# Kernel tuning notes

Measured on AMD Instinct MI355X. Metric: run time of the kernel, lower is better.

The kernel has to match this reference:

```python
"""Hybrid bidirectional encoder trunk (2 layers) applied to two request groups with shared weights.

Layer 0 (even): macaron half-SwiGLU -> [Conformer conv module | Hyena-2 bidirectional long conv] as parallel
                channel groups (one combined input projection, one output projection) -> macaron half-SwiGLU.
Layer 1 (odd):  macaron half-SwiGLU -> windowed GQA (+-128 tokens, ALiBi, per-head sink logit) -> macaron half-SwiGLU.
Every sub-layer: RMSNorm pre-norm, adaLN shift/scale/gate from a per-sequence conditioning vector. Final RMSNorm.

Inputs:  x_prompt (BATCH, SEQ, D_MODEL), x_sample (DEC_BATCH, DEC_SEQ, D_MODEL),
         c_prompt (BATCH, D_MODEL), c_sample (DEC_BATCH, D_MODEL), weights.
Outputs: (y_prompt (BATCH, SEQ, D_MODEL), y_sample (DEC_BATCH, DEC_SEQ, D_MODEL)).
"""
import math
import jax, jax.numpy as jnp
from jax import lax
import numpy as np

D_MODEL = 1024
BATCH = 2
SEQ = 16384
DEPTH = 2
DEC_BATCH = 1
DEC_SEQ = 16384

N_EVEN = (DEPTH + 1) // 2
N_ODD = DEPTH // 2
N_SUB = 3
D_FF = 2816
EPS = 1e-6
D_A = D_MODEL // 2
CONV_W = 31
D_B = D_MODEL // 2
HY_ORDER = 2
HY_SHORT = 3
HY_EMB = 33
HY_BANDS = (HY_EMB - 1) // 2
HY_HIDDEN = 64
HY_FAST_PCT = 0.3
HY_SLOW_PCT = 1.5
HY_TARGET = 1e-2
D_AB_IN = 2 * D_A + (HY_ORDER + 1) * D_B
N_HEADS = 16
N_KV = 4
GROUP = N_HEADS // N_KV
HEAD_DIM = 64
WINDOW = 128
BLOCK = 128
NEG = -1e30


def rms_norm(x, g):
    xf = x.astype(jnp.float32)
    y = xf * lax.rsqrt(jnp.mean(xf * xf, axis=-1, keepdims=True) + EPS)
    return (y * g.astype(jnp.float32)).astype(x.dtype)


def layer_norm(x, g, b):
    xf = x.astype(jnp.float32)
    mu = jnp.mean(xf, axis=-1, keepdims=True)
    var = jnp.mean(jnp.square(xf - mu), axis=-1, keepdims=True)
    y = (xf - mu) * lax.rsqrt(var + EPS)
    return (y * g.astype(jnp.float32) + b.astype(jnp.float32)).astype(x.dtype)


def modulate(h, shift, scale):
    return h * (1 + scale[:, None, :]) + shift[:, None, :]


def swiglu(h, w_in, w_out):
    g, u = jnp.split(h @ w_in, 2, axis=-1)
    return (jax.nn.silu(g) * u) @ w_out


def depthwise_conv(x, w, b):
    pad = w.shape[0] // 2
    y = lax.conv_general_dilated(
        x, w[:, None, :].astype(x.dtype), window_strides=(1,), padding=[(pad, pad)],
        dimension_numbers=("NWC", "WIO", "NWC"), feature_group_count=x.shape[-1])
    return y + b.astype(x.dtype)


def hyena_filters_freq(L, w1, b1, w2, b2, w3, freq):
    """Implicit two-sided filters for positions 0..L-1, returned as rfft over length 2L: (L+1, ORDER, D_B)."""
    f32 = jnp.float32
    t = jnp.linspace(0.0, 1.0, L, dtype=f32)
    w = 2.0 * math.pi * jnp.arange(L, dtype=f32) / L
    bands = jnp.linspace(1e-4, HY_BANDS - 1, HY_BANDS, dtype=f32)
    fw = w[:, None] * bands[None, :]
    feats = jnp.concatenate([t[:, None], jnp.cos(fw), -jnp.sin(fw)], axis=-1)
    fr = freq.astype(f32)
    h = jnp.sin(fr * (feats @ w1.astype(f32) + b1.astype(f32)))
    h = jnp.sin(fr * (h @ w2.astype(f32) + b2.astype(f32)))
    h = (h @ w3.astype(f32)).reshape(L, 2, HY_ORDER, D_B)
    max_decay = math.log(HY_TARGET) / HY_FAST_PCT
    min_decay = math.log(HY_TARGET) / HY_SLOW_PCT
    deltas = jnp.abs(jnp.linspace(min_decay, max_decay, D_B, dtype=f32))
    h = h * jnp.exp(-t[:, None] * deltas[None, :])[:, None, None, :]
    fwd, bwd = h[:, 0], h[:, 1]
    k = jnp.concatenate([fwd, jnp.zeros((1, HY_ORDER, D_B), f32), bwd[1:][::-1]], axis=0)
    k = k * lax.rsqrt(jnp.sum(k * k, axis=0, keepdims=True) + EPS)
    return jnp.fft.rfft(k, axis=0)


def fft_long_conv(z, k_f, skip):
    L = z.shape[1]
    zf = z.astype(jnp.float32)
    y = jnp.fft.irfft(jnp.fft.rfft(zf, n=2 * L, axis=1) * k_f[None], n=2 * L, axis=1)[:, :L]
    return (y + zf * skip.astype(jnp.float32)).astype(z.dtype)


def conv_hyena_mixer(h, w_in, conv_w, conv_b, ln_g, ln_b, short_w, short_b,
                     hw1, hb1, hw2, hb2, hw3, hfreq, hskip, w_out):
    L = h.shape[1]
    proj = h @ w_in
    a, bp = proj[..., :2 * D_A], proj[..., 2 * D_A:]
    a = jax.nn.glu(a, axis=-1)
    a = jax.nn.silu(layer_norm(depthwise_conv(a, conv_w, conv_b), ln_g, ln_b))
    bp = depthwise_conv(bp, short_w, short_b)
    v, x1, x2 = jnp.split(bp, 3, axis=-1)
    k_f = hyena_filters_freq(L, hw1, hb1, hw2, hb2, hw3, hfreq)
    z = x1 * fft_long_conv(v, k_f[:, 0], hskip[0])
    z = x2 * fft_long_conv(z, k_f[:, 1], hskip[1])
    return jnp.concatenate([a, z], axis=-1) @ w_out


def alibi_slopes():
    return np.asarray([2.0 ** (-8.0 * (i + 1) / N_HEADS) for i in range(N_HEADS)], np.float32)


def window_attention(h, w_qkv, sink, w_out):
    B, L, _ = h.shape
    nb = L // BLOCK
    qkv = h @ w_qkv
    nq, nk = N_HEADS * HEAD_DIM, N_KV * HEAD_DIM
    q = qkv[..., :nq].reshape(B, nb, BLOCK, N_KV, GROUP, HEAD_DIM)
    k = qkv[..., nq:nq + nk].reshape(B, L, N_KV, HEAD_DIM)
    v = qkv[..., nq + nk:].reshape(B, L, N_KV, HEAD_DIM)

    def band(t):
        tp = jnp.pad(t, ((0, 0), (BLOCK, BLOCK), (0, 0), (0, 0))).reshape(B, nb + 2, BLOCK, N_KV, HEAD_DIM)
        return jnp.concatenate([tp[:, :-2], tp[:, 1:-1], tp[:, 2:]], axis=2)

    kb, vb = band(k), band(v)
    s = jnp.einsum("bnqkgd,bnskd->bnkgqs", q, kb).astype(jnp.float32) * (HEAD_DIM ** -0.5)
    qi = np.arange(BLOCK)[:, None]
    kj = np.arange(3 * BLOCK)[None, :]
    dist = kj - BLOCK - qi
    kpos = (np.arange(nb)[:, None, None] - 1) * BLOCK + kj[None]
    valid = (np.abs(dist)[None] <= WINDOW) & (kpos >= 0) & (kpos < L)
    slopes = jnp.asarray(alibi_slopes()).reshape(N_KV, GROUP)
    bias = -slopes[:, :, None, None] * jnp.asarray(np.abs(dist), jnp.float32)[None, None]
    s = jnp.where(jnp.asarray(valid)[None, :, None, None], s + bias[None, None], NEG)
    snk = sink.astype(jnp.float32).reshape(N_KV, GROUP)[None, None, :, :, None]
    m = jnp.maximum(jnp.max(s, axis=-1), snk)
    p = jnp.exp(s - m[..., None])
    denom = jnp.sum(p, axis=-1) + jnp.exp(snk - m)
    o = jnp.einsum("bnkgqs,bnskd->bnqkgd", p, vb.astype(jnp.float32))
    o = o / jnp.moveaxis(denom, 4, 2)[..., None]
    return o.reshape(B, L, N_HEADS * HEAD_DIM).astype(h.dtype) @ w_out


def trunk(x, c, ada_w, ada_b, norm_g, ffn_w_in, ffn_w_out, final_g,
          ab_w_in, conv_w, conv_b, conv_ln_g, conv_ln_b, hy_short_w, hy_short_b,
          hy_w1, hy_b1, hy_w2, hy_b2, hy_w3, hy_freq, hy_skip, ab_w_out,
          attn_w_qkv, attn_sink, attn_w_out):
    cs = jax.nn.silu(c)
    for i in range(DEPTH):
        mod = cs @ ada_w[i] + ada_b[i]
        sh1, sc1, g1, sh2, sc2, g2, sh3, sc3, g3 = jnp.split(mod, 3 * N_SUB, axis=-1)
        h = modulate(rms_norm(x, norm_g[i, 0]), sh1, sc1)
        x = x + 0.5 * g1[:, None, :] * swiglu(h, ffn_w_in[i, 0], ffn_w_out[i, 0])
        h = modulate(rms_norm(x, norm_g[i, 1]), sh2, sc2)
        j = i // 2
        if i % 2 == 0:
            y = conv_hyena_mixer(h, ab_w_in[j], conv_w[j], conv_b[j], conv_ln_g[j], conv_ln_b[j],
                                 hy_short_w[j], hy_short_b[j], hy_w1[j], hy_b1[j], hy_w2[j], hy_b2[j],
                                 hy_w3[j], hy_freq[j], hy_skip[j], ab_w_out[j])
        else:
            y = window_attention(h, attn_w_qkv[j], attn_sink[j], attn_w_out[j])
        x = x + g2[:, None, :] * y
        h = modulate(rms_norm(x, norm_g[i, 2]), sh3, sc3)
        x = x + 0.5 * g3[:, None, :] * swiglu(h, ffn_w_in[i, 1], ffn_w_out[i, 1])
    return rms_norm(x, final_g)


def setup_inputs(seed: int = 0) -> dict:
    key = jax.random.key(seed)
    ks = iter(jax.random.split(key, 40))
    f32 = jnp.float32

    def nrm(shape, scale):
        return jax.random.normal(next(ks), shape, f32) * scale

    D = D_MODEL
    return {
        "x_prompt": nrm((BATCH, SEQ, D), 1.0),
        "x_sample": nrm((DEC_BATCH, DEC_SEQ, D), 1.0),
        "c_prompt": nrm((BATCH, D), 1.0),
        "c_sample": nrm((DEC_BATCH, D), 1.0),
        "ada_w": nrm((DEPTH, D, 3 * N_SUB * D), 0.02),
        "ada_b": nrm((DEPTH, 3 * N_SUB * D), 0.02),
        "norm_g": 1.0 + nrm((DEPTH, N_SUB, D), 0.05),
        "ffn_w_in": nrm((DEPTH, 2, D, 2 * D_FF), D ** -0.5),
        "ffn_w_out": nrm((DEPTH, 2, D_FF, D), D_FF ** -0.5),
        "final_g": 1.0 + nrm((D,), 0.05),
        "ab_w_in": nrm((N_EVEN, D, D_AB_IN), D ** -0.5),
        "conv_w": nrm((N_EVEN, CONV_W, D_A), CONV_W ** -0.5),
        "conv_b": nrm((N_EVEN, D_A), 0.02),
        "conv_ln_g": 1.0 + nrm((N_EVEN, D_A), 0.05),
        "conv_ln_b": nrm((N_EVEN, D_A), 0.02),
        "hy_short_w": nrm((N_EVEN, HY_SHORT, (HY_ORDER + 1) * D_B), HY_SHORT ** -0.5),
        "hy_short_b": nrm((N_EVEN, (HY_ORDER + 1) * D_B), 0.02),
        "hy_w1": nrm((N_EVEN, HY_EMB, HY_HIDDEN), HY_EMB ** -0.5),
        "hy_b1": nrm((N_EVEN, HY_HIDDEN), 0.1),
        "hy_w2": nrm((N_EVEN, HY_HIDDEN, HY_HIDDEN), HY_HIDDEN ** -0.5),
        "hy_b2": nrm((N_EVEN, HY_HIDDEN), 0.1),
        "hy_w3": nrm((N_EVEN, HY_HIDDEN, 2 * HY_ORDER * D_B), HY_HIDDEN ** -0.5),
        "hy_freq": 1.0 + nrm((N_EVEN, HY_HIDDEN), 0.1),
        "hy_skip": nrm((N_EVEN, HY_ORDER, D_B), 0.1),
        "ab_w_out": nrm((N_EVEN, D_A + D_B, D), (D_A + D_B) ** -0.5),
        "attn_w_qkv": nrm((N_ODD, D, (N_HEADS + 2 * N_KV) * HEAD_DIM), D ** -0.5),
        "attn_sink": nrm((N_ODD, N_HEADS), 0.5),
        "attn_w_out": nrm((N_ODD, N_HEADS * HEAD_DIM, D), (N_HEADS * HEAD_DIM) ** -0.5),
    }


def reference(x_prompt, x_sample, c_prompt, c_sample, ada_w, ada_b, norm_g, ffn_w_in, ffn_w_out,
              final_g, ab_w_in, conv_w, conv_b, conv_ln_g, conv_ln_b, hy_short_w, hy_short_b,
              hy_w1, hy_b1, hy_w2, hy_b2, hy_w3, hy_freq, hy_skip, ab_w_out,
              attn_w_qkv, attn_sink, attn_w_out):
    y_prompt = trunk(x_prompt, c_prompt, ada_w, ada_b, norm_g, ffn_w_in, ffn_w_out, final_g,
                     ab_w_in, conv_w, conv_b, conv_ln_g, conv_ln_b, hy_short_w, hy_short_b,
                     hy_w1, hy_b1, hy_w2, hy_b2, hy_w3, hy_freq, hy_skip, ab_w_out,
                     attn_w_qkv, attn_sink, attn_w_out)
    y_sample = trunk(x_sample, c_sample, ada_w, ada_b, norm_g, ffn_w_in, ffn_w_out, final_g,
                     ab_w_in, conv_w, conv_b, conv_ln_g, conv_ln_b, hy_short_w, hy_short_b,
                     hy_w1, hy_b1, hy_w2, hy_b2, hy_w3, hy_freq, hy_skip, ab_w_out,
                     attn_w_qkv, attn_sink, attn_w_out)
    return (y_prompt, y_sample)
```

## Files before the change

### kernel.hip

```cpp
#include <hip/hip_runtime.h>
#include <hip/hip_cooperative_groups.h>
#include <cstdio>
namespace cg = cooperative_groups;

#ifndef PM
#define PM 0xffff
#endif
#define EN(b) ((PM >> (b)) & 1)
#ifndef RM
#define RM 0
#endif
#define REP(b) for (int rep_ = 0; rep_ < 1 + ((RM >> (b)) & 1); ++rep_)
#ifndef N_LAUNCH_MODE
#define N_LAUNCH_MODE 1
#endif

#define LAS __attribute__((address_space(3)))
typedef unsigned short bf16_t;
typedef short bf16x8 __attribute__((ext_vector_type(8)));
typedef float f32x4 __attribute__((ext_vector_type(4)));
typedef float f32x16 __attribute__((ext_vector_type(16)));
typedef unsigned u32x4 __attribute__((ext_vector_type(4)));
typedef unsigned u32x2 __attribute__((ext_vector_type(2)));
typedef __bf16 bf16x2v __attribute__((ext_vector_type(2)));
// ... 466 lines not shown
    }
}
__device__ void final_norm_phase(float* x, const float* g) {
    const int tid_ = opaque_tid(); const int lane = tid_ & 63, w = tid_ >> 6;
    f32x4 gg[4];
#pragma unroll
    for (int i = 0; i < 4; ++i) gg[i] = *(const f32x4*)(g + i * 256 + lane * 4);
    for (int row = blockIdx.x * 8 + w; row < T; row += gridDim.x * 8) {
        float* xr = x + (size_t)row * 1024;
        f32x4 v[4]; float ss = 0.f;
#pragma unroll
        for (int i = 0; i < 4; ++i) { v[i] = *(const f32x4*)(xr + i * 256 + lane * 4); ss += v[i][0] * v[i][0] + v[i][1] * v[i][1] + v[i][2] * v[i][2] + v[i][3] * v[i][3]; }
#pragma unroll
        for (int o = 32; o > 0; o >>= 1) ss += __shfl_xor(ss, o);
        const float rstd = rsqrtf(ss * (1.0f / 1024.0f) + EPS);
#pragma unroll
        for (int i = 0; i < 4; ++i) *(f32x4*)(xr + i * 256 + lane * 4) = v[i] * rstd * gg[i];
    }
}

__device__ void conva_phase(const Args& a, const bf16_t* pa, bf16_t* cat, LAS unsigned char* lds) {
    const int tid = opaque_tid(), lane = tid & 63, w = tid >> 6;
    LAS bf16_t* glu = (LAS bf16_t*)lds;
    LAS float* stage = (LAS float*)(lds + 94 * 512 * 2);
    const float* cw = a.in[11]; const float* cb = a.in[12]; const float* lg = a.in[13]; const float* lb = a.in[14];
    float wt[31];
#pragma unroll
    for (int j = 0; j < 31; ++j) wt[j] = cw[j * 512 + tid];
    const float bias = cb[tid];
    float lgv[8], lbv[8];
#pragma unroll
    for (int i = 0; i < 8; ++i) { lgv[i] = lg[lane + 64 * i]; lbv[i] = lb[lane + 64 * i]; }
    for (int tile = blockIdx.x; tile < 768; tile += gridDim.x) {
        const int seq = tile >> 8, t0 = (tile & 255) * 64;
        __syncthreads();
        for (int idx = tid; idx < 94 * 64; idx += 512) {
            const int r = idx >> 6, cc = idx & 63, t = t0 - 15 + r;
            u32x4 res = (u32x4){0u, 0u, 0u, 0u};
            if (t >= 0 && t < L) {
                const bf16_t* rp = pa + (size_t)(seq * L + t) * 1024 + cc * 8;
                const u32x4 x1 = *(const u32x4*)rp, x2 = *(const u32x4*)(rp + 512);
#pragma unroll
                for (int q = 0; q < 4; ++q) res[q] = pk_bf16(bf_lo(x1[q]) * fsigmoid(bf_lo(x2[q])), bf_hi(x1[q]) * fsigmoid(bf_hi(x2[q])));
            }
            *(LAS u32x4*)(glu + r * 512 + cc * 8) = res;
        }
        __syncthreads();
        for (int chunk = 0; chunk < 8; ++chunk) {
            float o[8];
#pragma unroll
            for (int tt = 0; tt < 8; ++tt) o[tt] = bias;
#pragma unroll
            for (int i = 0; i < 38; ++i) {
                const float x = bf2f(glu[(chunk * 8 + i) * 512 + tid]);
#pragma unroll
                for (int tt = 0; tt < 8; ++tt) { const int j = i - tt; if (j >= 0 && j < 31) o[tt] += wt[j] * x; }
            }
#pragma unroll
            for (int tt = 0; tt < 8; ++tt) stage[tt * 512 + tid] = o[tt];
            __syncthreads();
            {
                float v[8]; float s = 0.f;
#pragma unroll
                for (int i = 0; i < 8; ++i) { v[i] = stage[w * 512 + lane + 64 * i]; s += v[i]; }
#pragma unroll
                for (int of = 32; of > 0; of >>= 1) s += __shfl_xor(s, of);
                const float mean = s * (1.0f / 512.0f);
                float q = 0.f;
#pragma unroll
                for (int i = 0; i < 8; ++i) { const float d = v[i] - mean; q += d * d; }
#pragma unroll
                for (int of = 32; of > 0; of >>= 1) q += __shfl_xor(q, of);
                const float rstd = rsqrtf(q * (1.0f / 512.0f) + EPS);
                bf16_t* op = cat + (size_t)(seq * L + t0 + chunk * 8 + w) * 1024;
#pragma unroll
                for (int i = 0; i < 8; ++i) { const float y = (v[i] - mean) * rstd * lgv[i] + lbv[i]; op[lane + 64 * i] = f2bf(y * fsigmoid(y)); }
            }
            __syncthreads();
        }
    }
    __syncthreads();
}

typedef float cf2 __attribute__((ext_vector_type(2)));
__device__ __forceinline__ cf2 mk2(float x, float y) { cf2 r; r.x = x; r.y = y; return r; }
__device__ __forceinline__ int fphys(int i) { return i + ((i >> 6) << 2); }
__device__ __forceinline__ cf2 cmul(cf2 a, cf2 b) { return mk2(a.x * b.x - a.y * b.y, a.x * b.y + a.y * b.x); }
template <bool INV> __device__ __forceinline__ void bf4(cf2& a, cf2& b, cf2& c, cf2& d) {
    const cf2 t0 = mk2(a.x + c.x, a.y + c.y), t1 = mk2(a.x - c.x, a.y - c.y), t2 = mk2(b.x + d.x, b.y + d.y);
    const cf2 e = mk2(b.x - d.x, b.y - d.y);
    const cf2 t3 = INV ? mk2(-e.y, e.x) : mk2(e.y, -e.x);
    a = mk2(t0.x + t2.x, t0.y + t2.y); b = mk2(t1.x + t3.x, t1.y + t3.y);
    c = mk2(t0.x - t2.x, t0.y - t2.y); d = mk2(t1.x - t3.x, t1.y - t3.y);
}
template <bool INV, int K16> __device__ __forceinline__ cf2 c16() {
    constexpr float cs[10] = {1.0f, 0.92387953251128674f, 0.70710678118654752f, 0.38268343236508977f, 0.0f, -0.38268343236508977f, -0.70710678118654752f, -0.92387953251128674f, -1.0f, -0.92387953251128674f};
    constexpr float sn[10] = {0.0f, 0.38268343236508977f, 0.70710678118654752f, 0.92387953251128674f, 1.0f, 0.92387953251128674f, 0.70710678118654752f, 0.38268343236508977f, 0.0f, -0.38268343236508977f};
    return mk2(cs[K16], INV ? sn[K16] : -sn[K16]);
}
template <bool INV, int J> __device__ __forceinline__ void tw16(cf2& x1, cf2& x2, cf2& x3) {
    if (J > 0) { x1 = cmul(x1, c16<INV, J>()); x2 = cmul(x2, c16<INV, 2 * J>()); x3 = cmul(x3, c16<INV, 3 * J>()); }
}
template <bool INV, int LOGQ> __device__ __forceinline__ void r16_pass(LAS cf2* F, int tid) {
    constexpr int Q = 1 << LOGQ;
#pragma unroll 1
    for (int bi = 0; bi < 2; ++bi) {
        const int b = tid + 512 * bi, pos = b & (Q - 1), grp = b >> LOGQ, base = (grp << (LOGQ + 4)) + pos;
        cf2 x[16];
        constexpr int PSTR = (Q >= 64) ? (Q + (Q >> 4)) : Q;
        LAS cf2* Fp = F + fphys(base);
#pragma unroll
        for (int r = 0; r < 16; ++r) x[r] = Fp[r * PSTR];
        int posv = pos; asm volatile("" : "+v"(posv));
        const float rev = (float)posv * (1.0f / (float)(16 * Q));
        const float sn = __builtin_amdgcn_sinf(rev), cs = __builtin_amdgcn_cosf(rev);
        const cf2 w1 = mk2(cs, INV ? sn : -sn);
        const cf2 w2 = cmul(w1, w1), w3 = cmul(w2, w1), w4 = cmul(w2, w2), w8 = cmul(w4, w4), w12 = cmul(w8, w4);
        if (!INV) {
#pragma unroll
            for (int j = 0; j < 4; ++j) {
                bf4<false>(x[j], x[j + 4], x[j + 8], x[j + 12]);
                x[j + 4] = cmul(x[j + 4], w1); x[j + 8] = cmul(x[j + 8], w2); x[j + 12] = cmul(x[j + 12], w3);
            }
            tw16<false, 1>(x[5], x[9], x[13]); tw16<false, 2>(x[6], x[10], x[14]); tw16<false, 3>(x[7], x[11], x[15]);
#pragma unroll
            for (int r = 0; r < 4; ++r) {
                bf4<false>(x[4 * r], x[4 * r + 1], x[4 * r + 2], x[4 * r + 3]);
                x[4 * r + 1] = cmul(x[4 * r + 1], w4); x[4 * r + 2] = cmul(x[4 * r + 2], w8); x[4 * r + 3] = cmul(x[4 * r + 3], w12);
            }
        } else {
#pragma unroll
            for (int r = 0; r < 4; ++r) {
                x[4 * r + 1] = cmul(x[4 * r + 1], w4); x[4 * r + 2] = cmul(x[4 * r + 2], w8); x[4 * r + 3] = cmul(x[4 * r + 3], w12);
                bf4<true>(x[4 * r], x[4 * r + 1], x[4 * r + 2], x[4 * r + 3]);
            }
            tw16<true, 1>(x[5], x[9], x[13]); tw16<true, 2>(x[6], x[10], x[14]); tw16<true, 3>(x[7], x[11], x[15]);
#pragma unroll
            for (int j = 0; j < 4; ++j) {
                x[j + 4] = cmul(x[j + 4], w1); x[j + 8] = cmul(x[j + 8], w2); x[j + 12] = cmul(x[j + 12], w3);
                bf4<true>(x[j], x[j + 4], x[j + 8], x[j + 12]);
            }
        }
#pragma unroll
        for (int r = 0; r < 16; ++r) Fp[r * PSTR] = x[r];
    }
}
template <bool INV> __device__ __forceinline__ void r4_pass(LAS cf2* F, int tid) {
#pragma unroll 2
    for (int bi = 0; bi < 8; ++bi) {
        const int b = tid + 512 * bi; const int p = fphys(4 * b);
        f32x4 u0 = *(LAS f32x4*)(F + p), u1 = *(LAS f32x4*)(F + p + 2);
        cf2 x0 = mk2(u0[0], u0[1]), x1 = mk2(u0[2], u0[3]), x2 = mk2(u1[0], u1[1]), x3 = mk2(u1[2], u1[3]);
        bf4<INV>(x0, x1, x2, x3);
        *(LAS f32x4*)(F + p) = (f32x4){x0.x, x0.y, x1.x, x1.y}; *(LAS f32x4*)(F + p + 2) = (f32x4){x2.x, x2.y, x3.x, x3.y};
    }
}
__device__ __forceinline__ void fft_fwd(LAS cf2* F, int tid) {
    r16_pass<false, 10>(F, tid); __syncthreads(); r16_pass<false, 6>(F, tid); __syncthreads(); r16_pass<false, 2>(F, tid); __syncthreads(); r4_pass<false>(F, tid);
}
__device__ __forceinline__ void fft_inv(LAS cf2* F, int tid) {
    r4_pass<true>(F, tid); __syncthreads(); r16_pass<true, 2>(F, tid); __syncthreads(); r16_pass<true, 6>(F, tid); __syncthreads(); r16_pass<true, 10>(F, tid);
}
typedef _Float16 h8v __attribute__((ext_vector_type(8)));
__device__ __forceinline__ void sconv8(const bf16_t* row, int n0, float w0, float w1, float w2, float b, float (&out)[8]) {
    const u32x4 q = *(const u32x4*)(row + n0);
    float x[10];
    x[0] = n0 > 0 ? bf2f(row[n0 - 1]) : 0.f;
    x[9] = n0 + 8 < L ? bf2f(row[n0 + 8]) : 0.f;
#pragma unroll
    for (int i = 0; i < 4; ++i) { x[1 + 2 * i] = bf_lo(q[i]); x[2 + 2 * i] = bf_hi(q[i]); }
#pragma unroll
    for (int e = 0; e < 8; ++e) out[e] = b + w0 * x[e] + w1 * x[e + 1] + w2 * x[e + 2];
}
template <bool DRY> __device__ void fft_phase(const Args& a, bf16_t* pbT, LAS unsigned char* lds) {
    const int tid = opaque_tid(), lane = tid & 63, w = tid >> 6;
    LAS cf2* F = (LAS cf2*)lds;
    LAS float* red = (LAS float*)(lds + 17408 * 8);
    LAS cf2* Fo = F + fphys(8 * tid);
    const half_t* KT = (const half_t*)(a.ws + WS_KT);
    unsigned char* scr = a.ws + WS_ACT + PBT_BYTES + (size_t)blockIdx.x * FFTSCR_PER_BLOCK;
    cf2* ybuf = (cf2*)scr;
    float* z1buf = (float*)(scr + 2ull * L * 8);
    const float* sw = a.in[15]; const float* sb = a.in[16]; const float* skip = a.in[23];
    const cf2 tstep = mk2(0.99999998161642933f, -1.9174759731070330e-4f);
    for (int ch = blockIdx.x; ch < 512; ch += gridDim.x) {
        const float vw0 = sw[ch], vw1 = sw[1536 + ch], vw2 = sw[3072 + ch], vb = sb[ch];
#pragma unroll 1
        for (int o = 0; o < 2; ++o) {
            const half_t* kf = KT + ((size_t)((o * 512 + ch) * 2) << 14); const half_t* kb = kf + L;
            const int xc = (o == 0 ? 512 : 1024) + ch;
            const float gw0 = sw[xc], gw1 = sw[1536 + xc], gw2 = sw[3072 + xc], gb = sb[xc];
            const float skp = skip[o * 512 + ch];
            float ss = 0.f;
#pragma unroll 1
            for (int g = 0; g < 4; ++g) {
                const int n0 = 8 * (tid + 512 * g);
                const h8v f = *(const h8v*)(kf + n0), bk = *(const h8v*)(kb + n0);
#pragma unroll
                for (int e = 0; e < 8; ++e) { const float ff = (float)f[e], bb = (n0 + e > 0) ? (float)bk[e] : 0.f; ss += ff * ff + bb * bb; }
            }
#pragma unroll
            for (int of = 32; of > 0; of >>= 1) ss += __shfl_xor(ss, of);
            __syncthreads();
            if (lane == 0) red[w] = ss;
            __syncthreads();
            float tot = 0.f;
#pragma unroll
            for (int ww = 0; ww < 8; ++ww) tot += red[ww];
            const float kscale = rsqrtf(tot + EPS) * (0.5f / (float)L);
#pragma unroll 1
            for (int br = 0; br < 2; ++br) {
                __syncthreads();
#pragma unroll 1
                for (int g = 0; g < 4; ++g) {
                    const int n0 = 8 * (tid + 512 * g);
                    const h8v f = *(const h8v*)(kf + n0), bc = *(const h8v*)(kb + (L - 8 - n0));
                    const float b0 = n0 > 0 ? (float)kb[L - n0] : 0.f;
                    float d[8];
#pragma unroll
                    for (int e = 0; e < 8; ++e) { const float bk = (e == 0) ? b0 : (float)bc[8 - e]; d[e] = (br == 0 ? (float)f[e] + bk : (float)f[e] - bk) * kscale; }
                    cf2 tw = mk2(1.f, 0.f);
                    if (br == 1) { const float rev = (float)n0 * (1.0f / (float)(2 * L)); tw = mk2(__builtin_amdgcn_cosf(rev), -__builtin_amdgcn_sinf(rev)); }
#pragma unroll
                    for (int e = 0; e < 8; e += 2) {
                        const cf2 t1 = cmul(tw, tstep);
                        const cf2 v0 = (br == 0) ? mk2(d[e], 0.f) : mk2(d[e] * tw.x, d[e] * tw.y);
                        const cf2 v1 = (br == 0) ? mk2(d[e + 1], 0.f) : mk2(d[e + 1] * t1.x, d[e + 1] * t1.y);
                        *(LAS f32x4*)(Fo + 4352 * g + e) = (f32x4){v0.x, v0.y, v1.x, v1.y};
                        tw = cmul(t1, tstep);
                    }
                }
                __syncthreads();
                fft_fwd(F, tid);
                __syncthreads();
                cf2 Kr[32];
#pragma unroll
                for (int g = 0; g < 4; ++g)
#pragma unroll
                    for (int e = 0; e < 8; e += 2) { const f32x4 t = *(const LAS f32x4*)(Fo + 4352 * g + e); Kr[g * 8 + e] = mk2(t[0], t[1]); Kr[g * 8 + e + 1] = mk2(t[2], t[3]); }
#pragma unroll 1
                for (int pk = 0; pk < 2; ++pk) {
                    __syncthreads();
#pragma unroll 1
                    for (int g = 0; g < 4; ++g) {
                        const int n0 = 8 * (tid + 512 * g);
                        float re[8], im[8];
                        if (o == 0) {
                            sconv8(pbT + ((size_t)((2 * pk) * 1536 + ch) << 14), n0, vw0, vw1, vw2, vb, re);
                            if (pk == 0) sconv8(pbT + ((size_t)(1536 + ch) << 14), n0, vw0, vw1, vw2, vb, im);
                        } else {
                            const f32x4 r0 = *(const f32x4*)(z1buf + (2 * pk) * L + n0), r1 = *(const f32x4*)(z1buf + (2 * pk) * L + n0 + 4);
#pragma unroll
                            for (int e = 0; e < 4; ++e) { re[e] = r0[e]; re[4 + e] = r1[e]; }
                            if (pk == 0) { const f32x4 i0 = *(const f32x4*)(z1buf + L + n0), i1 = *(const f32x4*)(z1buf + L + n0 + 4);
#pragma unroll
                                for (int e = 0; e < 4; ++e) { im[e] = i0[e]; im[4 + e] = i1[e]; } }
                        }
                        if (pk == 1) {
#pragma unroll
                            for (int e = 0; e < 8; ++e) im[e] = 0.f;
                        }
                        cf2 tw = mk2(1.f, 0.f);
                        if (br == 1) { const float rev = (float)n0 * (1.0f / (float)(2 * L)); tw = mk2(__builtin_amdgcn_cosf(rev), -__builtin_amdgcn_sinf(rev)); }
#pragma unroll
                        for (int e = 0; e < 8; e += 2) {
                            const cf2 t1 = cmul(tw, tstep);
                            cf2 v0 = mk2(re[e], im[e]), v1 = mk2(re[e + 1], im[e + 1]);
                            if (br == 1) { v0 = cmul(v0, tw); v1 = cmul(v1, t1); }
                            *(LAS f32x4*)(Fo + 4352 * g + e) = (f32x4){v0.x, v0.y, v1.x, v1.y};
                            tw = cmul(t1, tstep);
                        }
                    }
                    __syncthreads();
                    fft_fwd(F, tid);
                    __syncthreads();
#pragma unroll
                    for (int g = 0; g < 4; ++g)
#pragma unroll
                        for (int e = 0; e < 8; e += 2) {
                            const f32x4 t = *(const LAS f32x4*)(Fo + 4352 * g + e);
                            const cf2 p0 = cmul(mk2(t[0], t[1]), Kr[g * 8 + e]), p1 = cmul(mk2(t[2], t[3]), Kr[g * 8 + e + 1]);
                            *(LAS f32x4*)(Fo + 4352 * g + e) = (f32x4){p0.x, p0.y, p1.x, p1.y};
                        }
                    __syncthreads();
                    fft_inv(F, tid);
                    __syncthreads();
#pragma unroll 1
                    for (int g = 0; g < 4; ++g) {
                        const int n0 = 8 * (tid + 512 * g);
                        cf2 r[8];
#pragma unroll
                        for (int e = 0; e < 8; e += 2) { const f32x4 t = *(const LAS f32x4*)(Fo + 4352 * g + e); r[e] = mk2(t[0], t[1]); r[e + 1] = mk2(t[2], t[3]); }
                        cf2* yb = ybuf + pk * L + n0;
                        if (br == 0) {
#pragma unroll
                            for (int e = 0; e < 8; e += 2) *(f32x4*)(yb + e) = (f32x4){r[e].x, r[e].y, r[e + 1].x, r[e + 1].y};
                        } else {
                            const float rev = (float)n0 * (1.0f / (float)(2 * L));
                            cf2 tw = mk2(__builtin_amdgcn_cosf(rev), __builtin_amdgcn_sinf(rev));
                            const cf2 tstc = mk2(tstep.x, -tstep.y);
                            float yre[8], yim[8];
#pragma unroll
                            for (int e = 0; e < 8; e += 2) {
                                const f32x4 y0 = *(const f32x4*)(yb + e);
                                const cf2 t1 = cmul(tw, tstc);
                                const cf2 a0 = cmul(r[e], tw), a1 = cmul(r[e + 1], t1);
                                yre[e] = y0[0] + a0.x; yim[e] = y0[1] + a0.y; yre[e + 1] = y0[2] + a1.x; yim[e + 1] = y0[3] + a1.y;
                                tw = cmul(t1, tstc);
                            }
                            const int nseq = (pk == 0) ? 2 : 1;
#pragma unroll 1
                            for (int q = 0; q < nseq; ++q) {
                                const int s = 2 * pk + q;
                                float gate[8];
                                sconv8(pbT + ((size_t)(s * 1536 + xc) << 14), n0, gw0, gw1, gw2, gb, gate);
                                float* zp = z1buf + s * L + n0;
                                if (o == 0) {
                                    float vv[8];
                                    sconv8(pbT + ((size_t)(s * 1536 + ch) << 14), n0, vw0, vw1, vw2, vb, vv);
                                    float z[8];
#pragma unroll
                                    for (int e = 0; e < 8; ++e) z[e] = gate[e] * ((q == 0 ? yre[e] : yim[e]) + vv[e] * skp);
                                    *(f32x4*)zp = (f32x4){z[0], z[1], z[2], z[3]}; *(f32x4*)(zp + 4) = (f32x4){z[4], z[5], z[6], z[7]};
                                } else {
                                    const f32x4 z0 = *(const f32x4*)zp, z1 = *(const f32x4*)(zp + 4);
                                    float z[8];
#pragma unroll
                                    for (int e = 0; e < 8; ++e) z[e] = gate[e] * ((q == 0 ? yre[e] : yim[e]) + (e < 4 ? z0[e & 3] : z1[e & 3]) * skp);
                                    u32x4 wv; wv.x = pk_bf16(z[0], z[1]); wv.y = pk_bf16(z[2], z[3]); wv.z = pk_bf16(z[4], z[5]); wv.w = pk_bf16(z[6], z[7]);
                                    if (!DRY) *(u32x4*)(pbT + ((size_t)(s * 1536 + ch) << 14) + n0) = wv;
                                }
                            }
                        }
                    }
                }
            }
            __syncthreads();
        }
    }
    __syncthreads();
}

__device__ void ztrans_phase(const bf16_t* pbT, bf16_t* cat, LAS unsigned char* lds) {
    const int tid = opaque_tid();
    LAS unsigned* tl = (LAS unsigned*)lds;
    LAS bf16_t* tb = (LAS bf16_t*)lds;
    for (int tile = blockIdx.x; tile < 6144; tile += gridDim.x) {
        const int tt0 = (tile & 255) * 64, ct = (tile >> 8) & 7, s = tile >> 11;
        __syncthreads();
        { const int cc = tid >> 3, tk = (tid & 7) * 8;
          const u32x4 v = *(const u32x4*)(pbT + ((size_t)(s * 1536 + ct * 64 + cc) << 14) + tt0 + tk);
#pragma unroll
          for (int q = 0; q < 4; ++q) tl[cc * 33 + (tk >> 1) + q] = v[q]; }
        __syncthreads();
        { const int tt = tid >> 3, cg8 = (tid & 7) * 8; bf16_t e[8];
#pragma unroll
          for (int i = 0; i < 8; ++i) e[i] = tb[(cg8 + i) * 66 + tt];
          u32x4 wv; wv.x = e[0] | ((unsigned)e[1] << 16); wv.y = e[2] | ((unsigned)e[3] << 16); wv.z = e[4] | ((unsigned)e[5] << 16); wv.w = e[6] | ((unsigned)e[7] << 16);
          *(u32x4*)(cat + (size_t)(s * L + tt0 + tt) * 1024 + 512 + ct * 64 + cg8) = wv; }
    }
    __syncthreads();
}

__device__ void attn_phase(const Args& a, const bf16_t* qkv, bf16_t* ao, LAS unsigned char* lds) {
    const int tid = opaque_tid(), lane = tid & 63, w = tid >> 6, l31 = lane & 31, hh = lane >> 5;
    LAS bf16_t* Ks = (LAS bf16_t*)lds;
    LAS bf16_t* VT = (LAS bf16_t*)(lds + 384 * 72 * 2);
    const float* sink = a.in[26];
    for (int item = blockIdx.x; item < 1536; item += gridDim.x) {
        const int kvh = item & 3, qb = (item >> 2) & 127, seq = item >> 9;
        const int kb0 = qb * 128 - 128;
        __syncthreads();
        for (int idx = tid; idx < 384 * 8; idx += 512) {
            const int key = idx % 384, dc = idx / 384, kpos = kb0 + key;
            u32x4 kv = (u32x4){0u, 0u, 0u, 0u}, vv = (u32x4){0u, 0u, 0u, 0u};
            if (kpos >= 0 && kpos < L) { const bf16_t* rp = qkv + (size_t)(seq * L + kpos) * 1536 + kvh * 64 + dc * 8; kv = *(const u32x4*)(rp + 1024); vv = *(const u32x4*)(rp + 1280); }
            *(LAS u32x4*)(Ks + key * 72 + dc * 8) = kv;
#pragma unroll
            for (int i = 0; i < 8; ++i) VT[(dc * 8 + i) * 392 + key] = (bf16_t)((vv[i >> 1] >> (16 * (i & 1))) & 0xffffu);
        }
        __syncthreads();
        for (int uu = 0; uu < 2; ++uu) {
            const int u = w + 8 * uu, g = u >> 2, qs = u & 3, h = kvh * 4 + g, q0 = qb * 128 + 32 * qs;
            bf16x8 qf[4];
            const bf16_t* qp = qkv + (size_t)(seq * L + q0 + l31) * 1536 + h * 64 + 8 * hh;
#pragma unroll
            for (int ks = 0; ks < 4; ++ks) qf[ks] = *(const bf16x8*)(qp + 16 * ks);
            const float slope = exp2f(-0.5f * (float)(h + 1));
            float m = sink[h], lsum = 1.0f;
            f32x16 O0, O1;
#pragma unroll
// ... 153 lines not shown
```

Measured before the change: 5.997 ms.

## Switch FFT LDS buffer to split real/imag planes with two-butterfly-per-lane packing

Stores the FFT working array as separate real and imaginary float planes in LDS instead of interleaved complex pairs. Each thread now processes two adjacent radix-16 butterflies packed into 2-wide float vectors, so the two-iteration loop goes away and packed float math can be used. Twiddle generation is moved into a helper, and the multiply by the -j constant becomes a swap. The aim is fewer instructions and better LDS access in the Hyena FFT convolution, at the cost of higher register pressure from holding 16 two-wide complex values per thread.

```diff
diff --git a/kernel.hip b/kernel.hip
--- a/kernel.hip
+++ b/kernel.hip
@@ -572,84 +572,86 @@
     __syncthreads();
 }
 
-typedef float cf2 __attribute__((ext_vector_type(2)));
-__device__ __forceinline__ cf2 mk2(float x, float y) { cf2 r; r.x = x; r.y = y; return r; }
+typedef float v2 __attribute__((ext_vector_type(2)));
 __device__ __forceinline__ int fphys(int i) { return i + ((i >> 6) << 2); }
-__device__ __forceinline__ cf2 cmul(cf2 a, cf2 b) { return mk2(a.x * b.x - a.y * b.y, a.x * b.y + a.y * b.x); }
-template <bool INV> __device__ __forceinline__ void bf4(cf2& a, cf2& b, cf2& c, cf2& d) {
-    const cf2 t0 = mk2(a.x + c.x, a.y + c.y), t1 = mk2(a.x - c.x, a.y - c.y), t2 = mk2(b.x + d.x, b.y + d.y);
-    const cf2 e = mk2(b.x - d.x, b.y - d.y);
-    const cf2 t3 = INV ? mk2(-e.y, e.x) : mk2(e.y, -e.x);
-    a = mk2(t0.x + t2.x, t0.y + t2.y); b = mk2(t1.x + t3.x, t1.y + t3.y);
-    c = mk2(t0.x - t2.x, t0.y - t2.y); d = mk2(t1.x - t3.x, t1.y - t3.y);
-}
-template <bool INV, int K16> __device__ __forceinline__ cf2 c16() {
+struct C2 { v2 r, i; };
+__device__ __forceinline__ C2 cmul2(const C2& a, const C2& b) { C2 o; o.r = a.r * b.r - a.i * b.i; o.i = a.r * b.i + a.i * b.r; return o; }
+__device__ __forceinline__ C2 cmulc(const C2& a, float cr, float ci) { C2 o; o.r = a.r * cr - a.i * ci; o.i = a.r * ci + a.i * cr; return o; }
+template <bool INV> __device__ __forceinline__ void bf4(C2& a, C2& b, C2& c, C2& d) {
+    C2 t0, t1, t2, e, t3;
+    t0.r = a.r + c.r; t0.i = a.i + c.i; t1.r = a.r - c.r; t1.i = a.i - c.i; t2.r = b.r + d.r; t2.i = b.i + d.i; e.r = b.r - d.r; e.i = b.i - d.i;
+    if (INV) { t3.r = -e.i; t3.i = e.r; } else { t3.r = e.i; t3.i = -e.r; }
+    a.r = t0.r + t2.r; a.i = t0.i + t2.i; b.r = t1.r + t3.r; b.i = t1.i + t3.i; c.r = t0.r - t2.r; c.i = t0.i - t2.i; d.r = t1.r - t3.r; d.i = t1.i - t3.i;
+}
+template <bool INV, int K16> __device__ __forceinline__ C2 mulc16(const C2& a) {
     constexpr float cs[10] = {1.0f, 0.92387953251128674f, 0.70710678118654752f, 0.38268343236508977f, 0.0f, -0.38268343236508977f, -0.70710678118654752f, -0.92387953251128674f, -1.0f, -0.92387953251128674f};
     constexpr float sn[10] = {0.0f, 0.38268343236508977f, 0.70710678118654752f, 0.92387953251128674f, 1.0f, 0.92387953251128674f, 0.70710678118654752f, 0.38268343236508977f, 0.0f, -0.38268343236508977f};
-    return mk2(cs[K16], INV ? sn[K16] : -sn[K16]);
-}
-template <bool INV, int J> __device__ __forceinline__ void tw16(cf2& x1, cf2& x2, cf2& x3) {
-    if (J > 0) { x1 = cmul(x1, c16<INV, J>()); x2 = cmul(x2, c16<INV, 2 * J>()); x3 = cmul(x3, c16<INV, 3 * J>()); }
-}
-template <bool INV, int LOGQ> __device__ __forceinline__ void r16_pass(LAS cf2* F, int tid) {
+    if (K16 == 4) { C2 o; if (INV) { o.r = -a.i; o.i = a.r; } else { o.r = a.i; o.i = -a.r; } return o; }
+    return cmulc(a, cs[K16], INV ? sn[K16] : -sn[K16]);
+}
+template <bool INV, int LOGQ> __device__ __forceinline__ void r16_pass(LAS float* Fre, LAS float* Fim, int tid) {
     constexpr int Q = 1 << LOGQ;
-#pragma unroll 1
-    for (int bi = 0; bi < 2; ++bi) {
-        const int b = tid + 512 * bi, pos = b & (Q - 1), grp = b >> LOGQ, base = (grp << (LOGQ + 4)) + pos;
-        cf2 x[16];
-        constexpr int PSTR = (Q >= 64) ? (Q + (Q >> 4)) : Q;
-        LAS cf2* Fp = F + fphys(base);
-#pragma unroll
-        for (int r = 0; r < 16; ++r) x[r] = Fp[r * PSTR];
-        int posv = pos; asm volatile("" : "+v"(posv));
-        const float rev = (float)posv * (1.0f / (float)(16 * Q));
-        const float sn = __builtin_amdgcn_sinf(rev), cs = __builtin_amdgcn_cosf(rev);
-        const cf2 w1 = mk2(cs, INV ? sn : -sn);
-        const cf2 w2 = cmul(w1, w1), w3 = cmul(w2, w1), w4 = cmul(w2, w2), w8 = cmul(w4, w4), w12 = cmul(w8, w4);
-        if (!INV) {
-#pragma unroll
-            for (int j = 0; j < 4; ++j) {
-                bf4<false>(x[j], x[j + 4], x[j + 8], x[j + 12]);
-                x[j + 4] = cmul(x[j + 4], w1); x[j + 8] = cmul(x[j + 8], w2); x[j + 12] = cmul(x[j + 12], w3);
-            }
-            tw16<false, 1>(x[5], x[9], x[13]); tw16<false, 2>(x[6], x[10], x[14]); tw16<false, 3>(x[7], x[11], x[15]);
-#pragma unroll
-            for (int r = 0; r < 4; ++r) {
-                bf4<false>(x[4 * r], x[4 * r + 1], x[4 * r + 2], x[4 * r + 3]);
-                x[4 * r + 1] = cmul(x[4 * r + 1], w4); x[4 * r + 2] = cmul(x[4 * r + 2], w8); x[4 * r + 3] = cmul(x[4 * r + 3], w12);
-            }
-        } else {
-#pragma unroll
-            for (int r = 0; r < 4; ++r) {
-                x[4 * r + 1] = cmul(x[4 * r + 1], w4); x[4 * r + 2] = cmul(x[4 * r + 2], w8); x[4 * r + 3] = cmul(x[4 * r + 3], w12);
-                bf4<true>(x[4 * r], x[4 * r + 1], x[4 * r + 2], x[4 * r + 3]);
-            }
-            tw16<true, 1>(x[5], x[9], x[13]); tw16<true, 2>(x[6], x[10], x[14]); tw16<true, 3>(x[7], x[11], x[15]);
-#pragma unroll
-            for (int j = 0; j < 4; ++j) {
-                x[j + 4] = cmul(x[j + 4], w1); x[j + 8] = cmul(x[j + 8], w2); x[j + 12] = cmul(x[j + 12], w3);
-                bf4<true>(x[j], x[j + 4], x[j + 8], x[j + 12]);
-            }
-        }
-#pragma unroll
-        for (int r = 0; r < 16; ++r) Fp[r * PSTR] = x[r];
-    }
-}
-template <bool INV> __device__ __forceinline__ void r4_pass(LAS cf2* F, int tid) {
+    constexpr int PSTR = (Q >= 64) ? (Q + (Q >> 4)) : Q;
+    const int b0 = 2 * tid, pos0 = b0 & (Q - 1), grp = b0 >> LOGQ, base = (grp << (LOGQ + 4)) + pos0;
+    const int p = fphys(base);
+    C2 x[16];
+#pragma unroll
+    for (int r = 0; r < 16; ++r) { x[r].r = *(const LAS v2*)(Fre + p + r * PSTR); x[r].i = *(const LAS v2*)(Fim + p + r * PSTR); }
+    int posv = pos0; asm volatile("" : "+v"(posv));
+    const float rev0 = (float)posv * (1.0f / (float)(16 * Q)), rev1 = (float)(posv + 1) * (1.0f / (float)(16 * Q));
+    C2 w1; w1.r = (v2){__builtin_amdgcn_cosf(rev0), __builtin_amdgcn_cosf(rev1)};
+    { const v2 sn = (v2){__builtin_amdgcn_sinf(rev0), __builtin_amdgcn_sinf(rev1)}; w1.i = INV ? sn : -sn; }
+    const C2 w2 = cmul2(w1, w1), w3 = cmul2(w2, w1), w4 = cmul2(w2, w2), w8 = cmul2(w4, w4), w12 = cmul2(w8, w4);
+    if (!INV) {
+#pragma unroll
+        for (int j = 0; j < 4; ++j) {
+            bf4<false>(x[j], x[j + 4], x[j + 8], x[j + 12]);
+            x[j + 4] = cmul2(x[j + 4], w1); x[j + 8] = cmul2(x[j + 8], w2); x[j + 12] = cmul2(x[j + 12], w3);
+        }
+        x[5] = mulc16<false, 1>(x[5]); x[9] = mulc16<false, 2>(x[9]); x[13] = mulc16<false, 3>(x[13]);
+        x[6] = mulc16<false, 2>(x[6]); x[10] = mulc16<false, 4>(x[10]); x[14] = mulc16<false, 6>(x[14]);
+        x[7] = mulc16<false, 3>(x[7]); x[11] = mulc16<false, 6>(x[11]); x[15] = mulc16<false, 9>(x[15]);
+#pragma unroll
+        for (int r = 0; r < 4; ++r) {
+            bf4<false>(x[4 * r], x[4 * r + 1], x[4 * r + 2], x[4 * r + 3]);
+            x[4 * r + 1] = cmul2(x[4 * r + 1], w4); x[4 * r + 2] = cmul2(x[4 * r + 2], w8); x[4 * r + 3] = cmul2(x[4 * r + 3], w12);
+        }
+    } else {
+#pragma unroll
+        for (int r = 0; r < 4; ++r) {
+            x[4 * r + 1] = cmul2(x[4 * r + 1], w4); x[4 * r + 2] = cmul2(x[4 * r + 2], w8); x[4 * r + 3] = cmul2(x[4 * r + 3], w12);
+            bf4<true>(x[4 * r], x[4 * r + 1], x[4 * r + 2], x[4 * r + 3]);
+        }
+        x[5] = mulc16<true, 1>(x[5]); x[9] = mulc16<true, 2>(x[9]); x[13] = mulc16<true, 3>(x[13]);
+        x[6] = mulc16<true, 2>(x[6]); x[10] = mulc16<true, 4>(x[10]); x[14] = mulc16<true, 6>(x[14]);
+        x[7] = mulc16<true, 3>(x[7]); x[11] = mulc16<true, 6>(x[11]); x[15] = mulc16<true, 9>(x[15]);
+#pragma unroll
+        for (int j = 0; j < 4; ++j) {
+            x[j + 4] = cmul2(x[j + 4], w1); x[j + 8] = cmul2(x[j + 8], w2); x[j + 12] = cmul2(x[j + 12], w3);
+            bf4<true>(x[j], x[j + 4], x[j + 8], x[j + 12]);
+        }
+    }
+#pragma unroll
+    for (int r = 0; r < 16; ++r) { *(LAS v2*)(Fre + p + r * PSTR) = x[r].r; *(LAS v2*)(Fim + p + r * PSTR) = x[r].i; }
+}
+template <bool INV> __device__ __forceinline__ void r4_pass(LAS float* Fre, LAS float* Fim, int tid) {
 #pragma unroll 2
-    for (int bi = 0; bi < 8; ++bi) {
-        const int b = tid + 512 * bi; const int p = fphys(4 * b);
-        f32x4 u0 = *(LAS f32x4*)(F + p), u1 = *(LAS f32x4*)(F + p + 2);
-        cf2 x0 = mk2(u0[0], u0[1]), x1 = mk2(u0[2], u0[3]), x2 = mk2(u1[0], u1[1]), x3 = mk2(u1[2], u1[3]);
+    for (int bi = 0; bi < 4; ++bi) {
+        const int p = fphys(8 * (tid + 512 * bi));
+        const f32x4 ra = *(const LAS f32x4*)(Fre + p), rb = *(const LAS f32x4*)(Fre + p + 4), ia = *(const LAS f32x4*)(Fim + p), ib = *(const LAS f32x4*)(Fim + p + 4);
+        C2 x0, x1, x2, x3;
+        x0.r = (v2){ra[0], rb[0]}; x1.r = (v2){ra[1], rb[1]}; x2.r = (v2){ra[2], rb[2]}; x3.r = (v2){ra[3], rb[3]};
+        x0.i = (v2){ia[0], ib[0]}; x1.i = (v2){ia[1], ib[1]}; x2.i = (v2){ia[2], ib[2]}; x3.i = (v2){ia[3], ib[3]};
         bf4<INV>(x0, x1, x2, x3);
-        *(LAS f32x4*)(F + p) = (f32x4){x0.x, x0.y, x1.x, x1.y}; *(LAS f32x4*)(F + p + 2) = (f32x4){x2.x, x2.y, x3.x, x3.y};
-    }
-}
-__device__ __forceinline__ void fft_fwd(LAS cf2* F, int tid) {
-    r16_pass<false, 10>(F, tid); __syncthreads(); r16_pass<false, 6>(F, tid); __syncthreads(); r16_pass<false, 2>(F, tid); __syncthreads(); r4_pass<false>(F, tid);
-}
-__device__ __forceinline__ void fft_inv(LAS cf2* F, int tid) {
-    r4_pass<true>(F, tid); __syncthreads(); r16_pass<true, 2>(F, tid); __syncthreads(); r16_pass<true, 6>(F, tid); __syncthreads(); r16_pass<true, 10>(F, tid);
+        *(LAS f32x4*)(Fre + p) = (f32x4){x0.r[0], x1.r[0], x2.r[0], x3.r[0]}; *(LAS f32x4*)(Fre + p + 4) = (f32x4){x0.r[1], x1.r[1], x2.r[1], x3.r[1]};
+        *(LAS f32x4*)(Fim + p) = (f32x4){x0.i[0], x1.i[0], x2.i[0], x3.i[0]}; *(LAS f32x4*)(Fim + p + 4) = (f32x4){x0.i[1], x1.i[1], x2.i[1], x3.i[1]};
+    }
+}
+__device__ __forceinline__ void fft_fwd(LAS float* Fre, LAS float* Fim, int tid) {
+    r16_pass<false, 10>(Fre, Fim, tid); __syncthreads(); r16_pass<false, 6>(Fre, Fim, tid); __syncthreads(); r16_pass<false, 2>(Fre, Fim, tid); __syncthreads(); r4_pass<false>(Fre, Fim, tid);
+}
+__device__ __forceinline__ void fft_inv(LAS float* Fre, LAS float* Fim, int tid) {
+    r4_pass<true>(Fre, Fim, tid); __syncthreads(); r16_pass<true, 2>(Fre, Fim, tid); __syncthreads(); r16_pass<true, 6>(Fre, Fim, tid); __syncthreads(); r16_pass<true, 10>(Fre, Fim, tid);
 }
 typedef _Float16 h8v __attribute__((ext_vector_type(8)));
 __device__ __forceinline__ void sconv8(const bf16_t* row, int n0, float w0, float w1, float w2, float b, float (&out)[8]) {
@@ -662,17 +664,27 @@
 #pragma unroll
     for (int e = 0; e < 8; ++e) out[e] = b + w0 * x[e] + w1 * x[e + 1] + w2 * x[e + 2];
 }
+template <bool CONJ> __device__ __forceinline__ void tw8(int n0, float (&tr)[8], float (&ti)[8]) {
+    const float rev = (float)n0 * (1.0f / (float)(2 * L));
+    const float sr = 0.99999998161642933f, si = CONJ ? 1.9174759731070330e-4f : -1.9174759731070330e-4f;
+    tr[0] = __builtin_amdgcn_cosf(rev); ti[0] = CONJ ? __builtin_amdgcn_sinf(rev) : -__builtin_amdgcn_sinf(rev);
+#pragma unroll
+    for (int e = 1; e < 8; ++e) { tr[e] = tr[e - 1] * sr - ti[e - 1] * si; ti[e] = tr[e - 1] * si + ti[e - 1] * sr; }
+}
+__device__ __forceinline__ void st8(LAS float* p, const float (&v)[8]) { *(LAS f32x4*)p = (f32x4){v[0], v[1], v[2], v[3]}; *(LAS f32x4*)(p + 4) = (f32x4){v[4], v[5], v[6], v[7]}; }
+__device__ __forceinline__ void ld8(const LAS float* p, float (&v)[8]) { const f32x4 a = *(const LAS f32x4*)p, b = *(const LAS f32x4*)(p + 4);
+#pragma unroll
+    for (int e = 0; e < 4; ++e) { v[e] = a[e]; v[4 + e] = b[e]; } }
 template <bool DRY> __device__ void fft_phase(const Args& a, bf16_t* pbT, LAS unsigned char* lds) {
     const int tid = opaque_tid(), lane = tid & 63, w = tid >> 6;
-    LAS cf2* F = (LAS cf2*)lds;
+    LAS float* Fre = (LAS float*)lds; LAS float* Fim = Fre + 17408;
     LAS float* red = (LAS float*)(lds + 17408 * 8);
-    LAS cf2* Fo = F + fphys(8 * tid);
+    const int po = fphys(8 * tid);
     const half_t* KT = (const half_t*)(a.ws + WS_KT);
     unsigned char* scr = a.ws + WS_ACT + PBT_BYTES + (size_t)blockIdx.x * FFTSCR_PER_BLOCK;
-    cf2* ybuf = (cf2*)scr;
+    float* ybuf = (float*)scr;
     float* z1buf = (float*)(scr + 2ull * L * 8);
     const float* sw = a.in[15]; const float* sb = a.in[16]; const float* skip = a.in[23];
-    const cf2 tstep = mk2(0.99999998161642933f, -1.9174759731070330e-4f);
     for (int ch = blockIdx.x; ch < 512; ch += gridDim.x) {
         const float vw0 = sw[ch], vw1 = sw[1536 + ch], vw2 = sw[3072 + ch], vb = sb[ch];
 #pragma unroll 1
@@ -706,28 +718,29 @@
                     const int n0 = 8 * (tid + 512 * g);
                     const h8v f = *(const h8v*)(kf + n0), bc = *(const h8v*)(kb + (L - 8 - n0));
                     const float b0 = n0 > 0 ? (float)kb[L - n0] : 0.f;
-                    float d[8];
+                    float d[8], vr[8], vi[8];
 #pragma unroll
                     for (int e = 0; e < 8; ++e) { const float bk = (e == 0) ? b0 : (float)bc[8 - e]; d[e] = (br == 0 ? (float)f[e] + bk : (float)f[e] - bk) * kscale; }
-                    cf2 tw = mk2(1.f, 0.f);
-                    if (br == 1) { const float rev = (float)n0 * (1.0f / (float)(2 * L)); tw = mk2(__builtin_amdgcn_cosf(rev), -__builtin_amdgcn_sinf(rev)); }
-#pragma unroll
-                    for (int e = 0; e < 8; e += 2) {
-                        const cf2 t1 = cmul(tw, tstep);
-                        const cf2 v0 = (br == 0) ? mk2(d[e], 0.f) : mk2(d[e] * tw.x, d[e] * tw.y);
-                        const cf2 v1 = (br == 0) ? mk2(d[e + 1], 0.f) : mk2(d[e + 1] * t1.x, d[e + 1] * t1.y);
-                        *(LAS f32x4*)(Fo + 4352 * g + e) = (f32x4){v0.x, v0.y, v1.x, v1.y};
-                        tw = cmul(t1, tstep);
+                    if (br == 0) {
+#pragma unroll
+                        for (int e = 0; e < 8; ++e) { vr[e] = d[e]; vi[e] = 0.f; }
+                    } else {
+                        float tr[8], ti[8]; tw8<false>(n0, tr, ti);
+#pragma unroll
+                        for (int e = 0; e < 8; ++e) { vr[e] = d[e] * tr[e]; vi[e] = d[e] * ti[e]; }
                     }
+                    st8(Fre + po + 4352 * g, vr); st8(Fim + po + 4352 * g, vi);
                 }
                 __syncthreads();
-                fft_fwd(F, tid);
+                fft_fwd(Fre, Fim, tid);
                 __syncthreads();
-                cf2 Kr[32];
-#pragma unroll
-                for (int g = 0; g < 4; ++g)
-#pragma unroll
-                    for (int e = 0; e < 8; e += 2) { const f32x4 t = *(const LAS f32x4*)(Fo + 4352 * g + e); Kr[g * 8 + e] = mk2(t[0], t[1]); Kr[g * 8 + e + 1] = mk2(t[2], t[3]); }
+                float KrR[32], KrI[32];
+#pragma unroll
+                for (int g = 0; g < 4; ++g) {
+                    const f32x4 r0 = *(const LAS f32x4*)(Fre + po + 4352 * g), r1 = *(const LAS f32x4*)(Fre + po + 4352 * g + 4), i0 = *(const LAS f32x4*)(Fim + po + 4352 * g), i1 = *(const LAS f32x4*)(Fim + po + 4352 * g + 4);
+#pragma unroll
+                    for (int e = 0; e < 4; ++e) { KrR[g * 8 + e] = r0[e]; KrR[g * 8 + 4 + e] = r1[e]; KrI[g * 8 + e] = i0[e]; KrI[g * 8 + 4 + e] = i1[e]; }
+                }
 #pragma unroll 1
                 for (int pk = 0; pk < 2; ++pk) {
                     __syncthreads();
@@ -750,53 +763,44 @@
 #pragma unroll
                             for (int e = 0; e < 8; ++e) im[e] = 0.f;
                         }
-                        cf2 tw = mk2(1.f, 0.f);
-                        if (br == 1) { const float rev = (float)n0 * (1.0f / (float)(2 * L)); tw = mk2(__builtin_amdgcn_cosf(rev), -__builtin_amdgcn_sinf(rev)); }
-#pragma unroll
-                        for (int e = 0; e < 8; e += 2) {
-                            const cf2 t1 = cmul(tw, tstep);
-                            cf2 v0 = mk2(re[e], im[e]), v1 = mk2(re[e + 1], im[e + 1]);
-                            if (br == 1) { v0 = cmul(v0, tw); v1 = cmul(v1, t1); }
-                            *(LAS f32x4*)(Fo + 4352 * g + e) = (f32x4){v0.x, v0.y, v1.x, v1.y};
-                            tw = cmul(t1, tstep);
+                        if (br == 1) {
+                            float tr[8], ti[8]; tw8<false>(n0, tr, ti);
+#pragma unroll
+                            for (int e = 0; e < 8; ++e) { const float xr = re[e] * tr[e] - im[e] * ti[e], xi = re[e] * ti[e] + im[e] * tr[e]; re[e] = xr; im[e] = xi; }
                         }
+                        st8(Fre + po + 4352 * g, re); st8(Fim + po + 4352 * g, im);
                     }
                     __syncthreads();
-                    fft_fwd(F, tid);
+                    fft_fwd(Fre, Fim, tid);
                     __syncthreads();
 #pragma unroll
-                    for (int g = 0; g < 4; ++g)
-#pragma unroll
-                        for (int e = 0; e < 8; e += 2) {
-                            const f32x4 t = *(const LAS f32x4*)(Fo + 4352 * g + e);
-                            const cf2 p0 = cmul(mk2(t[0], t[1]), Kr[g * 8 + e]), p1 = cmul(mk2(t[2], t[3]), Kr[g * 8 + e + 1]);
-                            *(LAS f32x4*)(Fo + 4352 * g + e) = (f32x4){p0.x, p0.y, p1.x, p1.y};
-                        }
+                    for (int g = 0; g < 4; ++g) {
+                        float xr[8], xi[8], yr[8], yi[8];
+                        ld8(Fre + po + 4352 * g, xr); ld8(Fim + po + 4352 * g, xi);
+#pragma unroll
+                        for (int e = 0; e < 8; ++e) { yr[e] = xr[e] * KrR[g * 8 + e] - xi[e] * KrI[g * 8 + e]; yi[e] = xr[e] * KrI[g * 8 + e] + xi[e] * KrR[g * 8 + e]; }
+                        st8(Fre + po + 4352 * g, yr); st8(Fim + po + 4352 * g, yi);
+                    }
                     __syncthreads();
-                    fft_inv(F, tid);
+                    fft_inv(Fre, Fim, tid);
                     __syncthreads();
 #pragma unroll 1
                     for (int g = 0; g < 4; ++g) {
                         const int n0 = 8 * (tid + 512 * g);
-                        cf2 r[8];
-#pragma unroll
-                        for (int e = 0; e < 8; e += 2) { const f32x4 t = *(const LAS f32x4*)(Fo + 4352 * g + e); r[e] = mk2(t[0], t[1]); r[e + 1] = mk2(t[2], t[3]); }
-                        cf2* yb = ybuf + pk * L + n0;
+                        float rr[8], ri[8];
+                        ld8(Fre + po + 4352 * g, rr); ld8(Fim + po + 4352 * g, ri);
+                        float* ybr = ybuf + (size_t)pk * 2 * L + n0; float* ybi = ybr + L;
                         if (br == 0) {
-#pragma unroll
-                            for (int e = 0; e < 8; e += 2) *(f32x4*)(yb + e) = (f32x4){r[e].x, r[e].y, r[e + 1].x, r[e + 1].y};
+                            *(f32x4*)ybr = (f32x4){rr[0], rr[1], rr[2], rr[3]}; *(f32x4*)(ybr + 4) = (f32x4){rr[4], rr[5], rr[6], rr[7]};
+                            *(f32x4*)ybi = (f32x4){ri[0], ri[1], ri[2], ri[3]}; *(f32x4*)(ybi + 4) = (f32x4){ri[4], ri[5], ri[6], ri[7]};
                         } else {
-                            const float rev = (float)n0 * (1.0f / (float)(2 * L));
-                            cf2 tw = mk2(__builtin_amdgcn_cosf(rev), __builtin_amdgcn_sinf(rev));
-                            const cf2 tstc = mk2(tstep.x, -tstep.y);
+                            const f32x4 yr0 = *(const f32x4*)ybr, yr1 = *(const f32x4*)(ybr + 4), yi0 = *(const f32x4*)ybi, yi1 = *(const f32x4*)(ybi + 4);
+                            float tr[8], ti[8]; tw8<true>(n0, tr, ti);
                             float yre[8], yim[8];
 #pragma unroll
-                            for (int e = 0; e < 8; e += 2) {
-                                const f32x4 y0 = *(const f32x4*)(yb + e);
-                                const cf2 t1 = cmul(tw, tstc);
-                                const cf2 a0 = cmul(r[e], tw), a1 = cmul(r[e + 1], t1);
-                                yre[e] = y0[0] + a0.x; yim[e] = y0[1] + a0.y; yre[e + 1] = y0[2] + a1.x; yim[e + 1] = y0[3] + a1.y;
-                                tw = cmul(t1, tstc);
+                            for (int e = 0; e < 8; ++e) {
+                                yre[e] = (e < 4 ? yr0[e & 3] : yr1[e & 3]) + rr[e] * tr[e] - ri[e] * ti[e];
+                                yim[e] = (e < 4 ? yi0[e & 3] : yi1[e & 3]) + rr[e] * ti[e] + ri[e] * tr[e];
                             }
                             const int nseq = (pk == 0) ? 2 : 1;
 #pragma unroll 1
```

Result: faster. 5.781 ms (-3.6%).
